# Performance work log

Measured on AMD Instinct MI355X. Metric: run time of the kernel, lower is better.

## Reference

```python
import jax, jax.numpy as jnp
from jax import lax

D_MODEL = 1024
BATCH = 8
SEQ = 2048
DEPTH = 4
DEC_BATCH = 32
DEC_SEQ = 32
PAST_LEN = 1024

CHUNK = 64
WINDOW = 128
WIN_CHUNKS = WINDOW // CHUNK
HEAD_DIM = 64
N_HEADS = D_MODEL // HEAD_DIM
N_KV_HEADS = 4
GROUP = N_HEADS // N_KV_HEADS
Q_DIM = N_HEADS * HEAD_DIM
KV_DIM = N_KV_HEADS * HEAD_DIM
CONV_DIM = D_MODEL
CONV_WIDTH = 3
N_MEM = 256
MEM_HEADS = 4
MEM_HEAD_DIM = 64
MEM_DIM = MEM_HEADS * MEM_HEAD_DIM
D_FF = 4 * D_MODEL
EPS = 1e-6
ATTN_SCALE = HEAD_DIM ** -0.5
MEM_SCALE = MEM_HEAD_DIM ** -0.5
IN_COLS = Q_DIM + 2 * KV_DIM + 3 * CONV_DIM + 2 * D_MODEL
SPLITS = (Q_DIM, Q_DIM + KV_DIM, Q_DIM + 2 * KV_DIM, Q_DIM + 2 * KV_DIM + CONV_DIM,
          Q_DIM + 2 * KV_DIM + 2 * CONV_DIM, Q_DIM + 2 * KV_DIM + 3 * CONV_DIM,
          Q_DIM + 2 * KV_DIM + 3 * CONV_DIM + D_MODEL)


def rms_norm(x, g):
    xf = x.astype(jnp.float32)
    y = xf * lax.rsqrt(jnp.mean(xf * xf, axis=-1, keepdims=True) + EPS)
    return (y * g.astype(jnp.float32)).astype(x.dtype)


def alibi_slopes():
    return jnp.exp2(-8.0 * jnp.arange(1, N_HEADS + 1, dtype=jnp.float32) / N_HEADS)


def sink_softmax(s, sink):
    m = jnp.maximum(jnp.max(s, axis=-1, keepdims=True), sink)
    p = jnp.exp(s - m)
    return p / (jnp.sum(p, axis=-1, keepdims=True) + jnp.exp(sink - m))


def window_attn_prompt(q, k, v, sink):
    B, S = q.shape[0], q.shape[1]
    nb = S // CHUNK
    J = (WIN_CHUNKS + 1) * CHUNK
    pad = ((0, 0), (WIN_CHUNKS * CHUNK, 0), (0, 0), (0, 0))
    kp = jnp.pad(k, pad).reshape(B, nb + WIN_CHUNKS, CHUNK, N_KV_HEADS, HEAD_DIM)
    vp = jnp.pad(v, pad).reshape(B, nb + WIN_CHUNKS, CHUNK, N_KV_HEADS, HEAD_DIM)
    kb = jnp.concatenate([kp[:, j:j + nb] for j in range(WIN_CHUNKS + 1)], axis=2)
    vb = jnp.concatenate([vp[:, j:j + nb] for j in range(WIN_CHUNKS + 1)], axis=2)
    qb = q.reshape(B, nb, CHUNK, N_KV_HEADS, GROUP, HEAD_DIM)
    s = jnp.einsum('bnqkgd,bnjkd->bnkgqj', qb, kb, preferred_element_type=jnp.float32) * ATTN_SCALE
    qpos = jnp.arange(S, dtype=jnp.int32).reshape(nb, CHUNK)
    kpos = (jnp.arange(nb, dtype=jnp.int32)[:, None] - WIN_CHUNKS) * CHUNK + jnp.arange(J, dtype=jnp.int32)[None, :]
    dist = jnp.abs(qpos[:, :, None] - kpos[:, None, :]).astype(jnp.float32)
    slopes = alibi_slopes().reshape(N_KV_HEADS, GROUP)
    bias = -slopes[None, None, :, :, None, None] * dist[None, :, None, None, :, :]
    valid = (kpos >= 0)[None, :, None, None, None, :]
    s = jnp.where(valid, s + bias, jnp.finfo(jnp.float32).min)
    sk = sink.astype(jnp.float32).reshape(N_KV_HEADS, GROUP)[None, None, :, :, None, None]
    p = sink_softmax(s, sk)
    o = jnp.einsum('bnkgqj,bnjkd->bnqkgd', p.astype(v.dtype), vb)
    return o.reshape(B, S, Q_DIM)


def window_attn_sample(q, k_new, v_new, k_cache, v_cache, sink):
    Bd, n = q.shape[0], q.shape[1]
    rows = k_cache.shape[1]
    kk = jnp.concatenate([k_cache, k_new], axis=1)
    vv = jnp.concatenate([v_cache, v_new], axis=1)
    qg = q.reshape(Bd, n, N_KV_HEADS, GROUP, HEAD_DIM)
    s = jnp.einsum('bqkgd,bjkd->bkgqj', qg, kk, preferred_element_type=jnp.float32) * ATTN_SCALE
    qpos = PAST_LEN + jnp.arange(n, dtype=jnp.int32)
    kpos = PAST_LEN - rows + jnp.arange(rows + n, dtype=jnp.int32)
    dist = jnp.abs(qpos[:, None] - kpos[None, :]).astype(jnp.float32)
    slopes = alibi_slopes().reshape(N_KV_HEADS, GROUP)
    s = s - slopes[None, :, :, None, None] * dist[None, None, None]
    sk = sink.astype(jnp.float32).reshape(N_KV_HEADS, GROUP)[None, :, :, None, None]
    p = sink_softmax(s, sk)
    o = jnp.einsum('bkgqj,bjkd->bqkgd', p.astype(vv.dtype), vv)
    return o.reshape(Bd, n, Q_DIM)


def memory_kv(mem, g_mem, w_ckv):
    kv = rms_norm(mem, g_mem) @ w_ckv
    mk, mv = jnp.split(kv, 2, axis=-1)
    B = mem.shape[0]
    return (mk.reshape(B, N_MEM, MEM_HEADS, MEM_HEAD_DIM), mv.reshape(B, N_MEM, MEM_HEADS, MEM_HEAD_DIM))


def trunk_layer(x, attn_core, conv_left, mem_k, mem_v, g_mix, w_in, conv_w, w_attn_out, w_conv_out,
                w_mix_out, g_cross, w_cq, w_co, g_mlp, w_up, w_down):
    B, n = x.shape[0], x.shape[1]
    h = rms_norm(x, g_mix)
    z = h @ w_in
    q, k, v, ch, cb, cc, ga, gb = jnp.split(z, SPLITS, axis=-1)
    q = q.reshape(B, n, N_HEADS, HEAD_DIM)
    k = k.reshape(B, n, N_KV_HEADS, HEAD_DIM)
    v = v.reshape(B, n, N_KV_HEADS, HEAD_DIM)
    a = attn_core(q, k, v) @ w_attn_out
    u = cc * ch
    up = jnp.concatenate([conv_left, u], axis=1)
    conv = up[:, 0:n] * conv_w[0]
    for j in range(1, CONV_WIDTH):
        conv = conv + up[:, j:j + n] * conv_w[j]
    bo = (cb * conv) @ w_conv_out
    x = x + (jax.nn.sigmoid(ga) * a + jax.nn.sigmoid(gb) * bo) @ w_mix_out
    hc = rms_norm(x, g_cross)
    cq = (hc @ w_cq).reshape(B, n, MEM_HEADS, MEM_HEAD_DIM)
    s = jnp.einsum('bqhd,bmhd->bhqm', cq, mem_k, preferred_element_type=jnp.float32) * MEM_SCALE
    p = jax.nn.softmax(s, axis=-1)
    co = jnp.einsum('bhqm,bmhd->bqhd', p.astype(mem_v.dtype), mem_v).reshape(B, n, MEM_DIM)
    x = x + co @ w_co
    hm = rms_norm(x, g_mlp)
    x = x + jnp.square(jax.nn.relu(hm @ w_up)) @ w_down
    return x, k, v, up[:, -(CONV_WIDTH - 1):]


def setup_inputs(seed: int = 0) -> dict:
    key = jax.random.key(seed)
    ks = jax.random.split(key, 24)
    f32 = jnp.float32
    win_rows = min(WINDOW, PAST_LEN)

    def nrm(k, shape, scale):
        return jax.random.normal(k, shape, f32) * scale

    def gain(k, shape):
        return 1.0 + 0.05 * jax.random.normal(k, shape, f32)

    return {
        'x_prompt': nrm(ks[0], (BATCH, SEQ, D_MODEL), 1.0),
        'x_sample': nrm(ks[1], (DEC_BATCH, DEC_SEQ, D_MODEL), 1.0),
        'mem_prompt': nrm(ks[2], (BATCH, N_MEM, D_MODEL), 1.0),
        'cache_attn_k': nrm(ks[3], (DEPTH, DEC_BATCH, win_rows, N_KV_HEADS, HEAD_DIM), 1.0),
        'cache_attn_v': nrm(ks[4], (DEPTH, DEC_BATCH, win_rows, N_KV_HEADS, HEAD_DIM), 1.0),
        'state_conv': nrm(ks[5], (DEPTH, DEC_BATCH, CONV_WIDTH - 1, CONV_DIM), 1.0),
        'cache_mem_k': nrm(ks[6], (DEPTH, DEC_BATCH, N_MEM, MEM_HEADS, MEM_HEAD_DIM), 1.0),
        'cache_mem_v': nrm(ks[7], (DEPTH, DEC_BATCH, N_MEM, MEM_HEADS, MEM_HEAD_DIM), 1.0),
        'norm_mix_g': gain(ks[8], (DEPTH, D_MODEL)),
        'w_in': nrm(ks[9], (DEPTH, D_MODEL, IN_COLS), D_MODEL ** -0.5),
        'conv_w': nrm(ks[10], (DEPTH, CONV_WIDTH, CONV_DIM), CONV_WIDTH ** -0.5),
        'attn_sink': nrm(ks[11], (DEPTH, N_HEADS), 0.5),
        'w_attn_out': nrm(ks[12], (DEPTH, Q_DIM, D_MODEL), Q_DIM ** -0.5),
        'w_conv_out': nrm(ks[13], (DEPTH, CONV_DIM, D_MODEL), CONV_DIM ** -0.5),
        'w_mix_out': nrm(ks[14], (DEPTH, D_MODEL, D_MODEL), D_MODEL ** -0.5),
        'norm_cross_g': gain(ks[15], (DEPTH, D_MODEL)),
        'norm_mem_g': gain(ks[16], (DEPTH, D_MODEL)),
        'w_cq': nrm(ks[17], (DEPTH, D_MODEL, MEM_DIM), D_MODEL ** -0.5),
        'w_ckv': nrm(ks[18], (DEPTH, D_MODEL, 2 * MEM_DIM), D_MODEL ** -0.5),
        'w_co': nrm(ks[19], (DEPTH, MEM_DIM, D_MODEL), MEM_DIM ** -0.5),
        'norm_mlp_g': gain(ks[20], (DEPTH, D_MODEL)),
        'w_up': nrm(ks[21], (DEPTH, D_MODEL, D_FF), D_MODEL ** -0.5),
        'w_down': nrm(ks[22], (DEPTH, D_FF, D_MODEL), 0.5 * D_FF ** -0.5),
        'norm_final_g': gain(ks[23], (D_MODEL,)),
    }


def reference(x_prompt, x_sample, mem_prompt, cache_attn_k, cache_attn_v, state_conv, cache_mem_k, cache_mem_v,
              norm_mix_g, w_in, conv_w, attn_sink, w_attn_out, w_conv_out, w_mix_out, norm_cross_g, norm_mem_g,
              w_cq, w_ckv, w_co, norm_mlp_g, w_up, w_down, norm_final_g):
    xp = x_prompt
    xs = x_sample
    prompt_rows = min(WINDOW, xp.shape[1])
    kp_l, vp_l, cp_l, mkp_l, mvp_l = [], [], [], [], []
    ks_l, vs_l, cs_l = [], [], []
    for l in range(DEPTH):
        sink = attn_sink[l]
        shared = (norm_mix_g[l], w_in[l], conv_w[l], w_attn_out[l], w_conv_out[l], w_mix_out[l],
                  norm_cross_g[l], w_cq[l], w_co[l], norm_mlp_g[l], w_up[l], w_down[l])
        mk, mv = memory_kv(mem_prompt, norm_mem_g[l], w_ckv[l])
        zero_left = jnp.zeros((xp.shape[0], CONV_WIDTH - 1, CONV_DIM), xp.dtype)
        xp, kp, vp, cpst = trunk_layer(xp, lambda q, k, v: window_attn_prompt(q, k, v, sink),
                                       zero_left, mk, mv, *shared)
        kp_l.append(kp[:, -prompt_rows:])
        vp_l.append(vp[:, -prompt_rows:])
        cp_l.append(cpst)
        mkp_l.append(mk)
        mvp_l.append(mv)
        kc, vc = cache_attn_k[l], cache_attn_v[l]
        xs, kn, vn, csst = trunk_layer(xs, lambda q, k, v: window_attn_sample(q, k, v, kc, vc, sink),
                                       state_conv[l], cache_mem_k[l], cache_mem_v[l], *shared)
        ks_l.append(kn)
        vs_l.append(vn)
        cs_l.append(csst)
    y_prompt = rms_norm(xp, norm_final_g)
    y_sample = rms_norm(xs, norm_final_g)
    return (y_prompt, y_sample,
            jnp.stack(kp_l), jnp.stack(vp_l), jnp.stack(cp_l), jnp.stack(mkp_l), jnp.stack(mvp_l),
            jnp.stack(ks_l), jnp.stack(vs_l), jnp.stack(cs_l))
```

## Files before the change

kernel.hip:

```cpp
#include <hip/hip_runtime.h>
#include <hip/hip_cooperative_groups.h>
#include <cstdio>
#include <cstdint>
namespace cg = cooperative_groups;
namespace pg8 {
#define PG8_LAS __attribute__((address_space(3)))
typedef unsigned short bf16_t;
typedef short bf16x8 __attribute__((ext_vector_type(8)));
typedef float f32x4 __attribute__((ext_vector_type(4)));
typedef unsigned u32x4 __attribute__((ext_vector_type(4)));
constexpr int BM = 256, BK = 64, HALF = 128, HTB = HALF * BK * 2  , STAGE_BYTES = 8 * HTB, NXCD = 8, WGM = 8;

__host__ __device__ __forceinline__ int lds_byte(int r, int c) { const int st = (r >> 4) * 2 + (c >> 5), rr = r & 15, cc = c & 31, ob = rr * 64 + cc * 2; return st * 1024 + (ob ^ (((ob >> 9) & 1) << 5)); }
__host__ __device__ __forceinline__ void stage_rc(int b, int& R, int& C) { const int st = b / 1024, sb = b % 1024, swz = sb ^ (((sb >> 9) & 1) << 5); R = (st >> 1) * 16 + swz / 64; C = (st & 1) * 32 + (swz % 64) / 2; }
__host__ __device__ __forceinline__ int perm32(int rho) { const int n = rho >> 4, i = rho & 15; return 8 * (i >> 2) + 4 * n + (i & 3); }

struct Unit { int pm, pn; };
struct Gemm { const bf16_t* A; const bf16_t* Bt; int M, N, K; };

struct StaticOrder {
    int nM, nN, nwg, G, c;
    __host__ __device__ void init(int M, int N, int G_, int c_) { nM = M / BM; nN = N / BM; nwg = nM * nN; G = G_; c = c_; }
    __host__ __device__ bool next(int i, Unit& u) const {
        const long L = (long)i * G + c; if (L >= nwg) return false;
        int wgid = (int)L; { const int q = nwg / NXCD, r = nwg % NXCD, xcd = wgid % NXCD, off = wgid / NXCD; wgid = (xcd < r ? xcd * (q + 1) : r * (q + 1) + (xcd - r) * q) + off; }
        const int nig = WGM * nN, gid = wgid / nig, fm = gid * WGM, gsz = (nM - fm) < WGM ? (nM - fm) : WGM;
        u.pm = fm + ((wgid % nig) % gsz); u.pn = (wgid % nig) / gsz; return true;
    }
    __device__ __forceinline__ void a_ready(const Unit&) const {}
    __device__ __forceinline__ void done(const Unit&) const {}
};

template <class Epi, class Sched, bool ALIGN_EPI = false, bool SP2 = false>
__device__ __forceinline__ void gemm_phase(PG8_LAS unsigned char* lds, const Gemm g, const Sched& S, const Epi& E) {
    int tid_l = threadIdx.x; asm volatile("" : "+v"(tid_l)); const int tid = tid_l, wid = __builtin_amdgcn_readfirstlane(tid >> 6), lane = tid & 63, wr = wid >> 2, wc = wid & 3, fr = lane & 15, fq = lane >> 4;
    const int K = g.K, nt = K / BK;
    unsigned voffA[2], voffB[2];
#pragma unroll
    for (int i = 0; i < 2; ++i) { int R, C; stage_rc(tid * 16 + i * 8192, R, C); const int Rb = Epi::PERM ? ((R & ~31) + perm32(R & 31)) : R;
        voffA[i] = (unsigned)(R * K + C) * 2u; voffB[i] = (unsigned)(Rb * K + C) * 2u; }
    const size_t kstep = (size_t)(BK * 2);
    const size_t hstep = (size_t)HALF * K * 2;
    const size_t tstep = 2 * hstep;
    const unsigned ldsw = (unsigned)wid * 1024u;
    const int aoff = lds_byte(wr * 64 + fr, fq * 8), boff = lds_byte(wc * 32 + fr, fq * 8);
#define PG8_SA(b, h) (((b) * 2 + (h)) * HTB)
#define PG8_SB(b, h) ((4 + (b) * 2 + (h)) * HTB)
#define PG8_STAGE(bufoff, gbase, voff) do { _Pragma("unroll") for (int _i = 0; _i < 2; ++_i) \
        __builtin_amdgcn_global_load_lds((const unsigned*)((const char*)(gbase) + (voff)[_i]), (PG8_LAS unsigned*)(lds + (bufoff) + ldsw + _i * 8192), 16, 0, 0); } while (0)
#define PG8_LDA(dst, b, h) do { _Pragma("unroll") for (int m = 0; m < 4; ++m) _Pragma("unroll") for (int k = 0; k < 2; ++k) dst[m][k] = *(const PG8_LAS bf16x8*)(lds + PG8_SA(b, h) + aoff + m * 2048 + k * 1024); } while (0)
#define PG8_LDB(dst, b, h) do { _Pragma("unroll") for (int n = 0; n < 2; ++n) _Pragma("unroll") for (int k = 0; k < 2; ++k) dst[n][k] = *(const PG8_LAS bf16x8*)(lds + PG8_SB(b, h) + boff + n * 2048 + k * 1024); } while (0)
#define PG8_MMA(ai, bj, At, Bt) do { __builtin_amdgcn_s_setprio(1); _Pragma("unroll") for (int m = 0; m < 4; ++m) _Pragma("unroll") for (int n = 0; n < 2; ++n) _Pragma("unroll") for (int k = 0; k < 2; ++k) \
        acc[ai][bj][m][n] = __builtin_amdgcn_mfma_f32_16x16x32_bf16(Bt[n][k], At[m][k], acc[ai][bj][m][n], 0, 0, 0); __builtin_amdgcn_s_setprio(0); } while (0)
#define PG8_WAIT_V(n) asm volatile("s_waitcnt vmcnt(" #n ")" ::: "memory")
#define PG8_WAIT_L(n) asm volatile("s_waitcnt lgkmcnt(" #n ")" ::: "memory")
#define PG8_BAR __builtin_amdgcn_s_barrier()
#define PG8_SCHED __builtin_amdgcn_sched_barrier(0)
    Unit cur, nxt; int ui = 0;
    if (!S.next(0, cur)) return;
    f32x4 acc[2][2][4][2];
#pragma unroll
    for (int a = 0; a < 2; ++a)
#pragma unroll
        for (int b = 0; b < 2; ++b)
#pragma unroll
            for (int m = 0; m < 4; ++m)
#pragma unroll
                for (int n = 0; n < 2; ++n) acc[a][b][m][n] = (f32x4){0.f, 0.f, 0.f, 0.f};
    bf16x8 At[4][2], B0[2][2], B1[2][2];
    const char* cA = (const char*)g.A + (size_t)cur.pm * tstep; const char* cB = (const char*)g.Bt + (size_t)cur.pn * tstep;
    S.a_ready(cur);
    if constexpr (SP2) {
        PG8_STAGE(PG8_SB(0, 0), cB, voffB); PG8_STAGE(PG8_SB(0, 1), cB + hstep, voffB); PG8_STAGE(PG8_SA(0, 0), cA, voffA); PG8_STAGE(PG8_SA(0, 1), cA + hstep, voffA);
        if (wr == 1) PG8_BAR;
        PG8_WAIT_V(2); PG8_BAR;
        PG8_STAGE(PG8_SB(1, 0), cB + kstep, voffB); PG8_STAGE(PG8_SA(1, 0), cA + kstep, voffA); PG8_STAGE(PG8_SB(1, 1), cB + hstep + kstep, voffB);
        PG8_WAIT_V(6); PG8_BAR;
    } else {
        PG8_STAGE(PG8_SB(0, 0), cB, voffB); PG8_STAGE(PG8_SA(0, 0), cA, voffA); PG8_STAGE(PG8_SB(0, 1), cB + hstep, voffB); PG8_STAGE(PG8_SA(0, 1), cA + hstep, voffA);
        if (wr == 1) PG8_BAR;
        PG8_WAIT_V(4); PG8_BAR;
        PG8_STAGE(PG8_SB(1, 0), cB + kstep, voffB); PG8_STAGE(PG8_SA(1, 0), cA + kstep, voffA); PG8_STAGE(PG8_SB(1, 1), cB + hstep + kstep, voffB);
        PG8_WAIT_V(6); PG8_BAR;
    }
    for (;;) {
        const bool has_next = S.next(ui + 1, nxt);
        const char* nA = has_next ? (const char*)g.A + (size_t)nxt.pm * tstep : cA; const char* nB = has_next ? (const char*)g.Bt + (size_t)nxt.pn * tstep : cB;
        for (int t = 0; t < nt; t += 2) {
            const bool last = (t == nt - 2);
            const char* a1 = cA + (size_t)(t + 1) * kstep;
            const char* a2 = last ? nA : cA + (size_t)(t + 2) * kstep; const char* b2 = last ? nB : cB + (size_t)(t + 2) * kstep;
            const char* a3 = a2 + kstep; const char* b3 = b2 + kstep;
            if (last && has_next) S.a_ready(nxt);
            if constexpr (SP2) {
            PG8_LDB(B0, 0, 0); PG8_LDB(B1, 0, 1); PG8_SCHED; PG8_LDA(At, 0, 0); PG8_STAGE(PG8_SA(1, 1), a1 + hstep, voffA);
            PG8_WAIT_V(8); PG8_WAIT_L(0); PG8_BAR; PG8_MMA(0, 0, At, B0); PG8_MMA(0, 1, At, B1); PG8_BAR; PG8_SCHED;
            PG8_LDA(At, 0, 1); PG8_STAGE(PG8_SB(0, 0), b2, voffB); PG8_STAGE(PG8_SB(0, 1), b2 + hstep, voffB); PG8_STAGE(PG8_SA(0, 0), a2, voffA);
            PG8_WAIT_V(8); PG8_WAIT_L(0); PG8_BAR; PG8_MMA(1, 0, At, B0); PG8_MMA(1, 1, At, B1); PG8_BAR; PG8_SCHED;
            PG8_LDB(B0, 1, 0); PG8_LDB(B1, 1, 1); PG8_SCHED; PG8_LDA(At, 1, 0); PG8_STAGE(PG8_SA(0, 1), a2 + hstep, voffA);
            PG8_WAIT_V(8); PG8_WAIT_L(0); PG8_BAR; PG8_MMA(0, 0, At, B0); PG8_MMA(0, 1, At, B1); PG8_BAR; PG8_SCHED;
            PG8_LDA(At, 1, 1); PG8_STAGE(PG8_SB(1, 0), b3, voffB); PG8_STAGE(PG8_SB(1, 1), b3 + hstep, voffB); PG8_STAGE(PG8_SA(1, 0), a3, voffA);
            PG8_WAIT_V(8); PG8_WAIT_L(0); PG8_BAR; PG8_MMA(1, 0, At, B0); PG8_MMA(1, 1, At, B1); PG8_BAR; PG8_SCHED;
            } else {
            PG8_LDB(B0, 0, 0); PG8_SCHED; PG8_LDA(At, 0, 0); PG8_STAGE(PG8_SA(1, 1), a1 + hstep, voffA);
            PG8_WAIT_L(8); PG8_BAR; PG8_WAIT_L(0); PG8_MMA(0, 0, At, B0); PG8_BAR; PG8_SCHED;
            PG8_LDB(B1, 0, 1); PG8_STAGE(PG8_SB(0, 0), b2, voffB);
            PG8_BAR; PG8_WAIT_L(0); PG8_MMA(0, 1, At, B1); PG8_BAR;
            PG8_LDA(At, 0, 1); PG8_STAGE(PG8_SA(0, 0), a2, voffA);
            PG8_BAR; PG8_WAIT_L(0); PG8_MMA(1, 0, At, B0); PG8_BAR; PG8_SCHED;
            PG8_STAGE(PG8_SB(0, 1), b2 + hstep, voffB);
            PG8_WAIT_V(6); PG8_BAR; PG8_MMA(1, 1, At, B1); PG8_BAR;
            PG8_LDB(B0, 1, 0); PG8_SCHED; PG8_LDA(At, 1, 0); PG8_STAGE(PG8_SA(0, 1), a2 + hstep, voffA);
            PG8_WAIT_L(8); PG8_BAR; PG8_WAIT_L(0); PG8_MMA(0, 0, At, B0); PG8_BAR; PG8_SCHED;
            PG8_LDB(B1, 1, 1); PG8_STAGE(PG8_SB(1, 0), b3, voffB);
            PG8_BAR; PG8_WAIT_L(0); PG8_MMA(0, 1, At, B1); PG8_BAR;
            PG8_LDA(At, 1, 1); PG8_STAGE(PG8_SA(1, 0), a3, voffA);
            PG8_BAR; PG8_WAIT_L(0); PG8_MMA(1, 0, At, B0); PG8_BAR; PG8_SCHED;
            PG8_STAGE(PG8_SB(1, 1), b3 + hstep, voffB);
            PG8_WAIT_V(6); PG8_BAR; PG8_MMA(1, 1, At, B1); PG8_BAR;
            }
        }
        if constexpr (ALIGN_EPI) { if (wr == 0) PG8_BAR; }
        if constexpr (!Epi::AFTER_DRAIN) { E(acc, cur, wr, wc, fr, fq); S.done(cur); }
        if (!has_next) break;
#pragma unroll
        for (int a = 0; a < 2; ++a)
#pragma unroll
            for (int b = 0; b < 2; ++b)
#pragma unroll
                for (int m = 0; m < 4; ++m)
#pragma unroll
                    for (int n = 0; n < 2; ++n) acc[a][b][m][n] = (f32x4){0.f, 0.f, 0.f, 0.f};
        cur = nxt; cA = nA; cB = nB; ++ui;
        if constexpr (ALIGN_EPI) { if (wr == 1) PG8_BAR; }
    }
    PG8_WAIT_V(0);
    if constexpr (!ALIGN_EPI) { if (wr == 0) PG8_BAR; }
    PG8_BAR;
    if constexpr (Epi::AFTER_DRAIN) { E.fused(acc, cur, wr, wc, fr, fq, lds, wid, lane); S.done(cur); }
#undef PG8_SA
#undef PG8_SB
#undef PG8_STAGE
#undef PG8_LDA
#undef PG8_LDB
#undef PG8_MMA
#undef PG8_WAIT_V
#undef PG8_WAIT_L
#undef PG8_BAR
#undef PG8_SCHED
}
}

#define LAS __attribute__((address_space(3)))
typedef unsigned short bf16_t;
typedef short bf16x8 __attribute__((ext_vector_type(8)));
typedef short s16x4 __attribute__((ext_vector_type(4)));
typedef float f32x4 __attribute__((ext_vector_type(4)));
typedef float f32x16 __attribute__((ext_vector_type(16)));
typedef unsigned u32x4 __attribute__((ext_vector_type(4)));
typedef unsigned u32x2 __attribute__((ext_vector_type(2)));
typedef float f32x2_t __attribute__((ext_vector_type(2)));
typedef __bf16 bf16x2_t __attribute__((ext_vector_type(2)));

constexpr int DM = 1024, MP = 16384, MS = 1024, MT = MP + MS, NIN = 6656, FF = 4096, DEPTH = 4;
constexpr int SEQ = 2048, NB = 8, DB = 32, DSQ = 32;
constexpr float EPS = 1e-6f;
constexpr float LOG2E = 1.4426950408889634f;
constexpr size_t MiB = 1u << 20;
constexpr size_t WO_IN = 0, WO_AO = WO_IN + (size_t)NIN * DM, WO_CV = WO_AO + (size_t)DM * DM, WO_MIX = WO_CV + (size_t)DM * DM,
                 WO_CQ = WO_MIX + (size_t)DM * DM, WO_CKV = WO_CQ + (size_t)256 * DM, WO_CO = WO_CKV + (size_t)512 * DM,
                 WO_UP = WO_CO + (size_t)DM * 256, WO_DN = WO_UP + (size_t)FF * DM, W_LAYER = WO_DN + (size_t)DM * FF;
constexpr size_t WS_W = 1 * MiB, WS_XB = 150 * MiB, WS_SSQ = 184 * MiB, WS_MEMN = 186 * MiB, WS_MKV = 190 * MiB, WS_CQ = 198 * MiB, WS_CO = 207 * MiB,
                 WS_ZQ = 216 * MiB, WS_ZKV = 250 * MiB, WS_ZCH = 267 * MiB, WS_ZCB = 301 * MiB, WS_ZCC = 335 * MiB, WS_ZGA = 369 * MiB, WS_ZGB = 403 * MiB, WS_END = 437 * MiB;
constexpr size_t WS_HID = WS_ZQ;
static_assert(WS_W + W_LAYER * 2 * DEPTH <= WS_XB, "weights fit");
static_assert(WS_HID + (size_t)MT * FF * 2 <= WS_ZGA, "hid overlay");
constexpr size_t O_Y = 0, O_KP = 17825792, O_VP = 18874368, O_CP = 19922944, O_MKP = 19988480, O_MVP = 22085632, O_KS = 24182784, O_VS = 25231360, O_CS = 26279936;

__device__ __forceinline__ unsigned cvtpk(float lo, float hi) { f32x2_t v = {lo, hi}; bf16x2_t b = __builtin_convertvector(v, bf16x2_t); return __builtin_bit_cast(unsigned, b); }
__device__ __forceinline__ float bf2f(unsigned short b) { return __uint_as_float(((unsigned)b) << 16); }
__device__ __forceinline__ float bflo(unsigned w) { return __uint_as_float(w << 16); }
__device__ __forceinline__ float bfhi(unsigned w) { return __uint_as_float(w & 0xffff0000u); }
__device__ __forceinline__ float sigmoidf_(float x) { return __builtin_amdgcn_rcpf(1.0f + __builtin_amdgcn_exp2f(-x * LOG2E)); }
__device__ __forceinline__ float wave_sum(float v) {
#pragma unroll
// ... 58 lines not shown
    }
};
struct EpiGate1 {
    static constexpr bool PERM = true, AFTER_DRAIN = false;
    bf16_t* zga;
    __device__ __forceinline__ void operator()(const acc_t& acc, const pg8::Unit& u, int wr, int wc, int fr0, int fq0) const {
        int fr = fr0, fq = fq0; asm volatile("" : "+v"(fr), "+v"(fq));
        const int colw = u.pn * 256 + wc * 32 + 8 * fq;
#pragma unroll
        for (int ai = 0; ai < 2; ++ai) {
            u32x4 gw[4][2];
#pragma unroll
            for (int m = 0; m < 4; ++m)
#pragma unroll
                for (int bj = 0; bj < 2; ++bj) gw[m][bj] = *(const u32x4*)(zga + (size_t)(u.pm * 256 + ai * 128 + wr * 64 + m * 16 + fr) * 1024 + colw + bj * 128);
#pragma unroll
            for (int m = 0; m < 4; ++m)
#pragma unroll
                for (int bj = 0; bj < 2; ++bj) {
                    f32x4 g0, g1; unpack8(gw[m][bj], g0, g1);
                    f32x4 v0 = acc[ai][bj][m][0], v1 = acc[ai][bj][m][1];
#pragma unroll
                    for (int e = 0; e < 4; ++e) { v0[e] *= sigmoidf_(g0[e]); v1[e] *= sigmoidf_(g1[e]); }
                    *(u32x4*)(zga + (size_t)(u.pm * 256 + ai * 128 + wr * 64 + m * 16 + fr) * 1024 + colw + bj * 128) = pack8(v0, v1);
                }
        }
    }
};
struct EpiGate2 {
    static constexpr bool PERM = true, AFTER_DRAIN = false;
    bf16_t* zga; const bf16_t* zgb;
    __device__ __forceinline__ void operator()(const acc_t& acc, const pg8::Unit& u, int wr, int wc, int fr0, int fq0) const {
        int fr = fr0, fq = fq0; asm volatile("" : "+v"(fr), "+v"(fq));
        const int colw = u.pn * 256 + wc * 32 + 8 * fq;
#pragma unroll
        for (int ai = 0; ai < 2; ++ai) {
            u32x4 tw[4][2], gw[4][2];
#pragma unroll
            for (int m = 0; m < 4; ++m)
#pragma unroll
                for (int bj = 0; bj < 2; ++bj) { const size_t off = (size_t)(u.pm * 256 + ai * 128 + wr * 64 + m * 16 + fr) * 1024 + colw + bj * 128;
                    tw[m][bj] = *(const u32x4*)(zga + off); gw[m][bj] = *(const u32x4*)(zgb + off); }
#pragma unroll
            for (int m = 0; m < 4; ++m)
#pragma unroll
                for (int bj = 0; bj < 2; ++bj) {
                    const size_t off = (size_t)(u.pm * 256 + ai * 128 + wr * 64 + m * 16 + fr) * 1024 + colw + bj * 128;
                    f32x4 t0, t1, g0, g1; unpack8(tw[m][bj], t0, t1); unpack8(gw[m][bj], g0, g1);
                    f32x4 v0 = acc[ai][bj][m][0], v1 = acc[ai][bj][m][1];
#pragma unroll
                    for (int e = 0; e < 4; ++e) { v0[e] = t0[e] + v0[e] * sigmoidf_(g0[e]); v1[e] = t1[e] + v1[e] * sigmoidf_(g1[e]); }
                    *(u32x4*)(zga + off) = pack8(v0, v1);
                }
        }
    }
};
template <bool SCALE> struct EpiResidT {
    static constexpr bool PERM = true, AFTER_DRAIN = false;
    float* x; bf16_t* xb; float* ssq; const float* ssq_in;
    __device__ __forceinline__ void operator()(const acc_t& acc, const pg8::Unit& u, int wr, int wc, int fr0, int fq0) const {
        int fr = fr0, fq = fq0; asm volatile("" : "+v"(fr), "+v"(fq));
        const int colw = u.pn * 256 + wc * 32 + 8 * fq;
#pragma unroll
        for (int ai = 0; ai < 2; ++ai) {
            u32x4 xr[4][2]; float rs2[4];
#pragma unroll
            for (int m = 0; m < 4; ++m) {
                const int row = u.pm * 256 + ai * 128 + wr * 64 + m * 16 + fr;
#pragma unroll
                for (int bj = 0; bj < 2; ++bj) xr[m][bj] = *(const u32x4*)(xb + (size_t)row * 1024 + colw + bj * 128);
                if (SCALE) { const float r_ = row_rstd_q(ssq_in, row, fq); rs2[m] = r_ * r_; } else rs2[m] = 1.f;
            }
#pragma unroll
            for (int m = 0; m < 4; ++m) {
                const int row = u.pm * 256 + ai * 128 + wr * 64 + m * 16 + fr;
                float sq = 0.f;
#pragma unroll
                for (int bj = 0; bj < 2; ++bj) {
                    const size_t off = (size_t)row * 1024 + colw + bj * 128;
                    f32x4 x0, x1; unpack8(xr[m][bj], x0, x1);
                    const f32x4 v0 = SCALE ? x0 + acc[ai][bj][m][0] * rs2[m] : x0 + acc[ai][bj][m][0],
                                v1 = SCALE ? x1 + acc[ai][bj][m][1] * rs2[m] : x1 + acc[ai][bj][m][1];
                    *(u32x4*)(xb + off) = pack8(v0, v1);
                    sq += (v0[0] * v0[0] + v0[1] * v0[1]) + (v0[2] * v0[2] + v0[3] * v0[3]) + (v1[0] * v1[0] + v1[1] * v1[1]) + (v1[2] * v1[2] + v1[3] * v1[3]);
                }
                sq += __shfl_xor(sq, 16); sq += __shfl_xor(sq, 32);
                if (fq == 0) ssq[(size_t)row * 16 + u.pn * 4 + wc] = sq;
            }
        }
    }
};
template <int ACT> struct EpiScale {
    static constexpr bool PERM = true, AFTER_DRAIN = false;
    bf16_t* o; int ldc; const float* ssq;
    __device__ __forceinline__ void operator()(const acc_t& acc, const pg8::Unit& u, int wr, int wc, int fr0, int fq0) const {
        int fr = fr0, fq = fq0; asm volatile("" : "+v"(fr), "+v"(fq));
        const int colw = u.pn * 256 + wc * 32 + 8 * fq;
        float rsv[2][4];
#pragma unroll
        EPI_LOOP_ROWS rsv[ai][m] = row_rstd_q(ssq, u.pm * 256 + ai * 128 + wr * 64 + m * 16 + fr, fq);
#pragma unroll
        EPI_LOOP_ROWS {
            const int row = u.pm * 256 + ai * 128 + wr * 64 + m * 16 + fr;
            const float rs = rsv[ai][m];
#pragma unroll
            for (int bj = 0; bj < 2; ++bj) {
// ... 510 lines not shown
    asm volatile("s_waitcnt vmcnt(0)" ::: "memory");
    __syncthreads();
    if (threadIdx.x == 0) {
        unsigned* bar = b.bar; const unsigned bx = xb_xcc_id();
        __builtin_amdgcn_s_waitcnt(0);
        unsigned nloc = b.st[0], nx = b.st[1];
        if (nloc == 0u) { xcd_barrier_complete(bar, bx, nloc, nx); b.st[0] = nloc; b.st[1] = nx; }
        const unsigned old = xb_add(&bar[XB_XSUB(bx)], 1u);
        const unsigned gen = old / nloc;
        if (old + 1u == (gen + 1u) * nloc) {
            __builtin_amdgcn_fence(__ATOMIC_RELEASE, "agent");
            asm volatile("s_waitcnt vmcnt(0)" ::: "memory");
            const unsigned og = xb_add(&bar[XB_TOP], 1u);
            const unsigned tg = og / nx;
            if (og + 1u == (tg + 1u) * nx) xb_add(&bar[XB_TOPGEN], 1u);
            else XB_SPIN(xb_ld(&bar[XB_TOPGEN]) == tg, bar);
            __builtin_amdgcn_fence(__ATOMIC_ACQUIRE, "agent");
            xb_add(&bar[XB_XGEN(bx)], 1u);
            asm volatile("s_waitcnt vmcnt(0)" ::: "memory");
        } else {
            XB_SPIN(xb_ld(&bar[XB_XGEN(bx)]) == gen, bar);
            __builtin_amdgcn_fence(__ATOMIC_ACQUIRE, "agent");
            asm volatile("s_waitcnt vmcnt(0)" ::: "memory");
        }
    }
    __syncthreads();
}

constexpr int RING_BYTES = 131072, LDS_BYTES = 132096;
struct Args { const float* in[24]; float* out; unsigned char* ws; };

#define GEMM_PHASE(EpiT, E, A_, Bt_, M_, N_, K_, CIDX) do { int k_ = (K_); asm volatile("" : "+s"(k_)); pg8::Gemm g_{(const pg8::bf16_t*)(A_), (const pg8::bf16_t*)(Bt_), (M_), (N_), k_}; pg8::StaticOrder S_; S_.init((M_), (N_), G, (CIDX)); \
    pg8::gemm_phase<EpiT, pg8::StaticOrder, true, true>(lds, g_, S_, (E)); } while (0)

#define STILES(NT, LGN, A_, Bt_, K_, F_) STILES_(4, NT, LGN, A_, Bt_, K_, F_)
#define STILES_(KCH, NT, LGN, A_, Bt_, K_, F_) do { int ts_ = threadIdx.x, kk_ = (K_); asm volatile("" : "+v"(ts_)); asm volatile("" : "+s"(kk_)); \
    for (int t_ = bid; t_ < (NT); t_ += G) sgemm_tile<KCH>(lds, (A_), (Bt_), kk_, MP + (t_ >> (LGN)) * 64, (t_ & ((1 << (LGN)) - 1)) * 64, ts_, (F_)); } while (0)

constexpr int I_IN = 16 * (NIN / 32), I_SQ = 16 * 32, I_CQ = 16 * 8, I_CKV = 16 * 16, I_CO = 4 * 32, I_UP = 16 * 128, I_DN = 64 * 32;
constexpr int I_LAYER = I_IN + 3 * I_SQ + I_CQ + I_CKV + I_CO + I_UP + I_DN;
__device__ __forceinline__ void convert_weights(const Args& a, bf16_t* WT, LAS unsigned char* lds, int l, int nitems, int gw, int NGW, int wave, int lane) {
    LAS float* scr = (LAS float*)(lds + wave * 16384);
    bf16_t* wl = WT + (size_t)l * W_LAYER;
    for (int it = gw; it < nitems; it += NGW) {
        int r = it; { int ln = lane; asm volatile("" : "+v"(ln)); lane = ln; }
        if (r < I_IN) { transpose_item<true>(a.in[9] + (size_t)l * DM * NIN, DM, NIN, a.in[8] + l * DM, wl + WO_IN, scr, r, lane); continue; } r -= I_IN;
        if (r < I_SQ) { transpose_item(a.in[12] + (size_t)l * DM * DM, DM, DM, nullptr, wl + WO_AO, scr, r, lane); continue; } r -= I_SQ;
        if (r < I_SQ) { transpose_item(a.in[13] + (size_t)l * DM * DM, DM, DM, nullptr, wl + WO_CV, scr, r, lane); continue; } r -= I_SQ;
        if (r < I_SQ) { transpose_item(a.in[14] + (size_t)l * DM * DM, DM, DM, nullptr, wl + WO_MIX, scr, r, lane); continue; } r -= I_SQ;
        if (r < I_CQ) { transpose_item(a.in[17] + (size_t)l * DM * 256, DM, 256, a.in[15] + l * DM, wl + WO_CQ, scr, r, lane); continue; } r -= I_CQ;
        if (r < I_CO) { transpose_item(a.in[19] + (size_t)l * 256 * DM, 256, DM, nullptr, wl + WO_CO, scr, r, lane); continue; } r -= I_CO;
        if (r < I_UP) { transpose_item(a.in[21] + (size_t)l * DM * FF, DM, FF, a.in[20] + l * DM, wl + WO_UP, scr, r, lane); continue; } r -= I_UP;
        if (r < I_DN) { transpose_item(a.in[22] + (size_t)l * FF * DM, FF, DM, nullptr, wl + WO_DN, scr, r, lane); continue; } r -= I_DN;
        transpose_item(a.in[18] + (size_t)l * DM * 512, DM, 512, a.in[16] + l * DM, wl + WO_CKV, scr, r, lane);
    }
}

__global__ void __launch_bounds__(512, 2) fwd_mega(Args a) {
    extern __shared__ __attribute__((aligned(16))) unsigned char lds_raw[];
    cg::grid_group grid = cg::this_grid();
    LAS unsigned char* lds = (LAS unsigned char*)lds_raw;
    const int tid = threadIdx.x, lane = tid & 63, wave = __builtin_amdgcn_readfirstlane(tid >> 6);
    const int G = gridDim.x, bid = blockIdx.x;
    unsigned char* ws = a.ws; float* out = a.out;
    bf16_t* XB = (bf16_t*)(ws + WS_XB); float* SSQ = (float*)(ws + WS_SSQ); bf16_t* MEMN = (bf16_t*)(ws + WS_MEMN); bf16_t* MKV = (bf16_t*)(ws + WS_MKV);
    bf16_t* CQ = (bf16_t*)(ws + WS_CQ); bf16_t* CO = (bf16_t*)(ws + WS_CO);
    bf16_t* ZQ = (bf16_t*)(ws + WS_ZQ); bf16_t* ZKV = (bf16_t*)(ws + WS_ZKV); bf16_t* ZCH = (bf16_t*)(ws + WS_ZCH); bf16_t* ZCB = (bf16_t*)(ws + WS_ZCB);
    bf16_t* ZCC = (bf16_t*)(ws + WS_ZCC); bf16_t* ZGA = (bf16_t*)(ws + WS_ZGA); bf16_t* ZGB = (bf16_t*)(ws + WS_ZGB); bf16_t* HID = (bf16_t*)(ws + WS_HID);
    bf16_t* WT = (bf16_t*)(ws + WS_W);
    float* X = out + O_Y;
    volatile LAS unsigned* MISC = (volatile LAS unsigned*)(lds + RING_BYTES);
    if (tid < 64) MISC[tid] = 0u;
    __syncthreads();
    XcdBarrier bar = xcd_barrier_post((unsigned*)ws + 1024, MISC + 8);
#define SEAM() xcd_barrier(bar)

    {
        const int gw = bid * 8 + wave, NGW = G * 8;
        convert_weights(a, WT, lds, 0, I_LAYER, gw, NGW, wave, lane);
        for (int m = gw; m < MT + 2048; m += 2 * NGW) {
            const int mB = m + NGW; const bool hasB = mB < MT + 2048; const int mb = hasB ? mB : m;
            const float* srcA = m < MP ? a.in[0] + (size_t)m * DM : m < MT ? a.in[1] + (size_t)(m - MP) * DM : a.in[2] + (size_t)(m - MT) * DM;
            const float* srcB = mb < MP ? a.in[0] + (size_t)mb * DM : mb < MT ? a.in[1] + (size_t)(mb - MP) * DM : a.in[2] + (size_t)(mb - MT) * DM;
            bf16_t* dA = m < MT ? XB + (size_t)m * DM : MEMN + (size_t)(m - MT) * DM; bf16_t* dB = mb < MT ? XB + (size_t)mb * DM : MEMN + (size_t)(mb - MT) * DM;
            row_prep2(srcA, nullptr, dA, m < MT ? SSQ + (size_t)m * 16 : nullptr, m >= MT,
                      srcB, nullptr, dB, mb < MT ? SSQ + (size_t)mb * 16 : nullptr, mb >= MT, hasB, lane);
        }
    }
    if (a.ws == nullptr) grid.sync();
    SEAM();

    float* SSQ1 = (float*)(ws + WS_ZGA - 2 * MiB);
    int si = 0;
#define SQ(i_) ((i_) ? SSQ1 : SSQ)
    for (int l = 0; l < DEPTH; ++l) {
        const bf16_t* wl = WT + (size_t)l * W_LAYER;
        {
            EpiZ E{ZQ, ZKV, ZCH, ZCB, ZCC, ZGA, ZGB, SQ(si), out + O_KP + (size_t)l * NB * 128 * 256, out + O_VP + (size_t)l * NB * 128 * 256,
                   out + O_KS + (size_t)l * DB * DSQ * 256, out + O_VS + (size_t)l * DB * DSQ * 256};
            { int c1 = bid; asm volatile("" : "+s"(c1)); GEMM_PHASE(EpiZ, E, XB, wl + WO_IN, MT, NIN, DM, c1); }
        }
        SEAM();
        {
            int t2 = threadIdx.x; asm volatile("" : "+v"(t2));
            for (int half = 0; half < 2; ++half) {
                if (((half ^ bid) & 1) == 0) swa_phase(l, lds, ZQ, ZKV, a.in[3], a.in[4], a.in[11], t2, bid, G);
                else {
                    for (int wi = G - 1 - bid; wi < MT / 64; wi += G)
                        conv_item(wi, ZCH, ZCB, ZCC, a.in[10] + (size_t)l * 3 * DM, a.in[5] + (size_t)l * DB * 2 * DM, out + O_CP + (size_t)l * NB * 2 * DM, out + O_CS + (size_t)l * DB * 2 * DM, t2);
                }
            }
        }
        SEAM();
        {
            EpiGate1 E1{ZGA}; GEMM_PHASE(EpiGate1, E1, ZQ, wl + WO_AO, MP, DM, DM, bid);
            EpiGate2 E2{ZGA, ZGB}; GEMM_PHASE(EpiGate2, E2, ZCB, wl + WO_CV, MP, DM, DM, bid);
            { int ts_ = threadIdx.x, kk_ = DM; asm volatile("" : "+v"(ts_)); asm volatile("" : "+s"(kk_));
              for (int t_ = bid; t_ < 256; t_ += G) sgemm_tile_gate2(lds, ZQ, wl + WO_AO, ZCB, wl + WO_CV, kk_, MP + (t_ >> 4) * 64, (t_ & 15) * 64, ts_, ZGA, ZGB); }
        }
        SEAM();
        {
            EpiResidT<false> E{X, XB, SQ(si ^ 1), nullptr}; GEMM_PHASE(EpiResidT<false>, E, ZGA, wl + WO_MIX, MP, DM, DM, bid); SResid F{X, XB, SQ(si ^ 1), nullptr}; STILES(256, 4, ZGA, wl + WO_MIX, DM, F); si ^= 1;
        }
        SEAM();
        {
            EpiScale<0> E{CQ, 256, SQ(si)}; GEMM_PHASE(EpiScale<0>, E, XB, wl + WO_CQ, MT, 256, DM, bid);
            {
                EpiMemKV EM{MKV + (size_t)l * 2048 * 512, out + O_MKP + (size_t)l * 2048 * 256, out + O_MVP + (size_t)l * 2048 * 256};
                GEMM_PHASE(EpiMemKV, EM, MEMN, wl + WO_CKV, 2048, 512, DM, (bid + G - 68) % G);
            }
            if (bid >= 84 && l + 1 < DEPTH) convert_weights(a, WT, lds, l + 1, I_LAYER, (bid - 84) * 8 + wave, (G - 84) * 8, wave, lane);
        }
        SEAM();
        {
            int t6 = threadIdx.x; asm volatile("" : "+v"(t6));
            xa_phase(l, lds, CQ, CO, MKV + (size_t)l * 2048 * 512, a.in[6], a.in[7], t6, bid, G);
        }
        SEAM();
        {
            EpiResidT<false> E{X, XB, SQ(si ^ 1), nullptr}; GEMM_PHASE(EpiResidT<false>, E, CO, wl + WO_CO, MP, DM, 256, bid); SResid F{X, XB, SQ(si ^ 1), nullptr}; STILES_(1, 256, 4, CO, wl + WO_CO, 256, F); si ^= 1;
        }
        SEAM();
        {
            EpiRelu2 E{HID, FF}; GEMM_PHASE(EpiRelu2, E, XB, wl + WO_UP, MT, FF, DM, bid);
        }
        SEAM();
        {
            EpiResidT<true> E{X, XB, SQ(si ^ 1), SQ(si)}; GEMM_PHASE(EpiResidT<true>, E, HID, wl + WO_DN, MP, DM, FF, bid); SResid F{X, XB, SQ(si ^ 1), SQ(si)}; STILES(256, 4, HID, wl + WO_DN, FF, F); si ^= 1;
        }
        SEAM();
    }
    {
        const float* gf = a.in[23];
        int tf = threadIdx.x; asm volatile("" : "+v"(tf)); const int lane = tf & 63, wave = tf >> 6;
        const f32x4* gr = (const f32x4*)gf + lane * 4;
        const f32x4 h0 = gr[0], h1 = gr[1], h2 = gr[2], h3 = gr[3];
        for (int m = bid * 8 + wave; m < MT; m += G * 16) {
            const int m2 = m + G * 8; const bool has2 = m2 < MT; const int mb = has2 ? m2 : m;
            const float rsa = row_rstd(SQ(si), m), rsb = row_rstd(SQ(si), mb);
            const u32x4* pa = (const u32x4*)(XB + (size_t)m * DM) + lane * 2; const u32x4* pb = (const u32x4*)(XB + (size_t)mb * DM) + lane * 2;
            const u32x4 wa0 = pa[0], wa1 = pa[1], wb0 = pb[0], wb1 = pb[1];
            f32x4 a0, a1, a2, a3, b0, b1, b2, b3; unpack8(wa0, a0, a1); unpack8(wa1, a2, a3); unpack8(wb0, b0, b1); unpack8(wb1, b2, b3);
            f32x4* ya = (f32x4*)(X + (size_t)m * DM) + lane * 4; f32x4* yb = (f32x4*)(X + (size_t)mb * DM) + lane * 4;
            ya[0] = a0 * rsa * h0; ya[1] = a1 * rsa * h1; ya[2] = a2 * rsa * h2; ya[3] = a3 * rsa * h3;
            if (has2) { yb[0] = b0 * rsb * h0; yb[1] = b1 * rsb * h1; yb[2] = b2 * rsb * h2; yb[3] = b3 * rsb * h3; }
        }
    }
}

extern "C" void kernel_launch(void* const* d_in, const int* in_sizes, int n_in, void* d_out, int out_size, void* d_ws, size_t ws_size, hipStream_t stream) {
    static int grid = 0;
    if (grid == 0) {
        int dev = 0, cus = 0, per_cu = 0;
        hipGetDevice(&dev);
        hipDeviceGetAttribute(&cus, hipDeviceAttributeMultiprocessorCount, dev);
        hipFuncSetAttribute((const void*)fwd_mega, hipFuncAttributeMaxDynamicSharedMemorySize, LDS_BYTES);
        hipOccupancyMaxActiveBlocksPerMultiprocessor(&per_cu, (const void*)fwd_mega, 512, LDS_BYTES);
        if (per_cu < 1) per_cu = 1;
        grid = cus * per_cu;
        if (ws_size < WS_END) fprintf(stderr, "kernel_launch: workspace too small: %zu < %zu\n", ws_size, (size_t)WS_END);
        (void)hipGetLastError();
    }
    hipMemsetAsync(d_ws, 0, 65536, stream);
    Args a{};
// ... 7 lines not shown
```

Measured before the change: 3.449 ms.

## Chain gate GEMM pair in one accumulator and hoist memory-KV projections to layer zero

The two gate GEMMs (attention-out and conv-out) become one paired schedule. The second half accumulates into the same registers after the first half's epilogue pre-scales the partial sum by the ratio of the two sigmoid gates. This removes one read-modify-write of the gated buffer and the separate epilogue pass. The memory K/V projection for all four layers is moved into the layer-0 input-projection phase, with all CKV weights converted up front, so later layers drop that GEMM and free more blocks for weight conversion. The rescaling through exp/rcp ratios changes numerics and could overflow for extreme gate values. Putting four layers of memory-KV work into layer 0 also lengthens that phase.

```diff
diff --git a/kernel.hip b/kernel.hip
--- a/kernel.hip
+++ b/kernel.hip
@@ -15,8 +15,10 @@
 __host__ __device__ __forceinline__ void stage_rc(int b, int& R, int& C) { const int st = b / 1024, sb = b % 1024, swz = sb ^ (((sb >> 9) & 1) << 5); R = (st >> 1) * 16 + swz / 64; C = (st & 1) * 32 + (swz % 64) / 2; }
 __host__ __device__ __forceinline__ int perm32(int rho) { const int n = rho >> 4, i = rho & 15; return 8 * (i >> 2) + 4 * n + (i & 3); }
 
-struct Unit { int pm, pn; };
-struct Gemm { const bf16_t* A; const bf16_t* Bt; int M, N, K; };
+struct Unit { int pm, pn, half; };
+struct Gemm { const bf16_t* A; const bf16_t* Bt; int M, N, K; const bf16_t* A2 = nullptr; const bf16_t* Bt2 = nullptr; };
+template <class E, class = void> struct epi_chain_t { static constexpr bool v = false; };
+template <class E> struct epi_chain_t<E, decltype((void)E::CHAIN)> { static constexpr bool v = E::CHAIN; };
 
 struct StaticOrder {
     int nM, nN, nwg, G, c;
@@ -30,7 +32,13 @@
     __device__ __forceinline__ void a_ready(const Unit&) const {}
     __device__ __forceinline__ void done(const Unit&) const {}
 };
-
+struct PairOrder {
+    StaticOrder S;
+    __host__ __device__ void init(int M, int N, int G_, int c_) { S.init(M, N, G_, c_); }
+    __host__ __device__ bool next(int i, Unit& u) const { if (!S.next(i >> 1, u)) return false; u.half = i & 1; return true; }
+    __device__ __forceinline__ void a_ready(const Unit&) const {}
+    __device__ __forceinline__ void done(const Unit&) const {}
+};
 template <class Epi, class Sched, bool ALIGN_EPI = false, bool SP2 = false>
 __device__ __forceinline__ void gemm_phase(PG8_LAS unsigned char* lds, const Gemm g, const Sched& S, const Epi& E) {
     int tid_l = threadIdx.x; asm volatile("" : "+v"(tid_l)); const int tid = tid_l, wid = __builtin_amdgcn_readfirstlane(tid >> 6), lane = tid & 63, wr = wid >> 2, wc = wid & 3, fr = lane & 15, fq = lane >> 4;
@@ -68,7 +76,9 @@
 #pragma unroll
                 for (int n = 0; n < 2; ++n) acc[a][b][m][n] = (f32x4){0.f, 0.f, 0.f, 0.f};
     bf16x8 At[4][2], B0[2][2], B1[2][2];
+    constexpr bool CH = epi_chain_t<Epi>::v;
     const char* cA = (const char*)g.A + (size_t)cur.pm * tstep; const char* cB = (const char*)g.Bt + (size_t)cur.pn * tstep;
+    if constexpr (CH) { if (cur.half) { cA = (const char*)g.A2 + (size_t)cur.pm * tstep; cB = (const char*)g.Bt2 + (size_t)cur.pn * tstep; } }
     S.a_ready(cur);
     if constexpr (SP2) {
         PG8_STAGE(PG8_SB(0, 0), cB, voffB); PG8_STAGE(PG8_SB(0, 1), cB + hstep, voffB); PG8_STAGE(PG8_SA(0, 0), cA, voffA); PG8_STAGE(PG8_SA(0, 1), cA + hstep, voffA);
@@ -86,6 +96,7 @@
     for (;;) {
         const bool has_next = S.next(ui + 1, nxt);
         const char* nA = has_next ? (const char*)g.A + (size_t)nxt.pm * tstep : cA; const char* nB = has_next ? (const char*)g.Bt + (size_t)nxt.pn * tstep : cB;
+        if constexpr (CH) { if (has_next && nxt.half) { nA = (const char*)g.A2 + (size_t)nxt.pm * tstep; nB = (const char*)g.Bt2 + (size_t)nxt.pn * tstep; } }
         for (int t = 0; t < nt; t += 2) {
             const bool last = (t == nt - 2);
             const char* a1 = cA + (size_t)(t + 1) * kstep;
@@ -123,6 +134,7 @@
         if constexpr (ALIGN_EPI) { if (wr == 0) PG8_BAR; }
         if constexpr (!Epi::AFTER_DRAIN) { E(acc, cur, wr, wc, fr, fq); S.done(cur); }
         if (!has_next) break;
+        if (!(CH && cur.half == 0)) {
 #pragma unroll
         for (int a = 0; a < 2; ++a)
 #pragma unroll
@@ -131,6 +143,7 @@
                 for (int m = 0; m < 4; ++m)
 #pragma unroll
                     for (int n = 0; n < 2; ++n) acc[a][b][m][n] = (f32x4){0.f, 0.f, 0.f, 0.f};
+        }
         cur = nxt; cA = nA; cB = nB; ++ui;
         if constexpr (ALIGN_EPI) { if (wr == 1) PG8_BAR; }
     }
@@ -295,6 +308,55 @@
                     for (int e = 0; e < 4; ++e) { v0[e] = t0[e] + v0[e] * sigmoidf_(g0[e]); v1[e] = t1[e] + v1[e] * sigmoidf_(g1[e]); }
                     *(u32x4*)(zga + off) = pack8(v0, v1);
                 }
+        }
+    }
+};
+struct EpiGatePair {
+    static constexpr bool PERM = true, AFTER_DRAIN = false, CHAIN = true;
+    bf16_t* zga; const bf16_t* zgb;
+    __device__ __forceinline__ void operator()(f32x4 (&acc)[2][2][4][2], const pg8::Unit& u, int wr, int wc, int fr0, int fq0) const {
+        int fr = fr0, fq = fq0; asm volatile("" : "+v"(fr), "+v"(fq));
+        const int colw = u.pn * 256 + wc * 32 + 8 * fq;
+        if (u.half == 0) {
+#pragma unroll
+            for (int ai = 0; ai < 2; ++ai) {
+                u32x4 aw[4][2], gw[4][2];
+#pragma unroll
+                for (int m = 0; m < 4; ++m)
+#pragma unroll
+                    for (int bj = 0; bj < 2; ++bj) { const size_t off = (size_t)(u.pm * 256 + ai * 128 + wr * 64 + m * 16 + fr) * 1024 + colw + bj * 128;
+                        aw[m][bj] = *(const u32x4*)(zga + off); gw[m][bj] = *(const u32x4*)(zgb + off); }
+#pragma unroll
+                for (int m = 0; m < 4; ++m)
+#pragma unroll
+                    for (int bj = 0; bj < 2; ++bj) {
+                        f32x4 a0, a1, g0, g1; unpack8(aw[m][bj], a0, a1); unpack8(gw[m][bj], g0, g1);
+#pragma unroll
+                        for (int e = 0; e < 4; ++e) {
+                            acc[ai][bj][m][0][e] *= (1.0f + __builtin_amdgcn_exp2f(-g0[e] * LOG2E)) * __builtin_amdgcn_rcpf(1.0f + __builtin_amdgcn_exp2f(-a0[e] * LOG2E));
+                            acc[ai][bj][m][1][e] *= (1.0f + __builtin_amdgcn_exp2f(-g1[e] * LOG2E)) * __builtin_amdgcn_rcpf(1.0f + __builtin_amdgcn_exp2f(-a1[e] * LOG2E));
+                        }
+                    }
+            }
+        } else {
+#pragma unroll
+            for (int ai = 0; ai < 2; ++ai) {
+                u32x4 gw[4][2];
+#pragma unroll
+                for (int m = 0; m < 4; ++m)
+#pragma unroll
+                    for (int bj = 0; bj < 2; ++bj) gw[m][bj] = *(const u32x4*)(zgb + (size_t)(u.pm * 256 + ai * 128 + wr * 64 + m * 16 + fr) * 1024 + colw + bj * 128);
+#pragma unroll
+                for (int m = 0; m < 4; ++m)
+#pragma unroll
+                    for (int bj = 0; bj < 2; ++bj) {
+                        f32x4 g0, g1; unpack8(gw[m][bj], g0, g1);
+                        f32x4 v0 = acc[ai][bj][m][0], v1 = acc[ai][bj][m][1];
+#pragma unroll
+                        for (int e = 0; e < 4; ++e) { v0[e] *= sigmoidf_(g0[e]); v1[e] *= sigmoidf_(g1[e]); }
+                        *(u32x4*)(zga + (size_t)(u.pm * 256 + ai * 128 + wr * 64 + m * 16 + fr) * 1024 + colw + bj * 128) = pack8(v0, v1);
+                    }
+            }
         }
     }
 };
@@ -911,7 +973,8 @@
         if (r < I_CO) { transpose_item(a.in[19] + (size_t)l * 256 * DM, 256, DM, nullptr, wl + WO_CO, scr, r, lane); continue; } r -= I_CO;
         if (r < I_UP) { transpose_item(a.in[21] + (size_t)l * DM * FF, DM, FF, a.in[20] + l * DM, wl + WO_UP, scr, r, lane); continue; } r -= I_UP;
         if (r < I_DN) { transpose_item(a.in[22] + (size_t)l * FF * DM, FF, DM, nullptr, wl + WO_DN, scr, r, lane); continue; } r -= I_DN;
-        transpose_item(a.in[18] + (size_t)l * DM * 512, DM, 512, a.in[16] + l * DM, wl + WO_CKV, scr, r, lane);
+        const int ll = r / I_CKV; r -= ll * I_CKV;
+        transpose_item(a.in[18] + (size_t)ll * DM * 512, DM, 512, a.in[16] + ll * DM, WT + (size_t)ll * W_LAYER + WO_CKV, scr, r, lane);
     }
 }
 
@@ -936,7 +999,7 @@
 
     {
         const int gw = bid * 8 + wave, NGW = G * 8;
-        convert_weights(a, WT, lds, 0, I_LAYER, gw, NGW, wave, lane);
+        convert_weights(a, WT, lds, 0, I_LAYER + 3 * I_CKV, gw, NGW, wave, lane);
         for (int m = gw; m < MT + 2048; m += 2 * NGW) {
             const int mB = m + NGW; const bool hasB = mB < MT + 2048; const int mb = hasB ? mB : m;
             const float* srcA = m < MP ? a.in[0] + (size_t)m * DM : m < MT ? a.in[1] + (size_t)(m - MP) * DM : a.in[2] + (size_t)(m - MT) * DM;
@@ -958,6 +1021,12 @@
             EpiZ E{ZQ, ZKV, ZCH, ZCB, ZCC, ZGA, ZGB, SQ(si), out + O_KP + (size_t)l * NB * 128 * 256, out + O_VP + (size_t)l * NB * 128 * 256,
                    out + O_KS + (size_t)l * DB * DSQ * 256, out + O_VS + (size_t)l * DB * DSQ * 256};
             { int c1 = bid; asm volatile("" : "+s"(c1)); GEMM_PHASE(EpiZ, E, XB, wl + WO_IN, MT, NIN, DM, c1); }
+            if (l == 0) {
+                for (int ll = 0; ll < DEPTH; ++ll) {
+                    EpiMemKV EM{MKV + (size_t)ll * 2048 * 512, out + O_MKP + (size_t)ll * 2048 * 256, out + O_MVP + (size_t)ll * 2048 * 256};
+                    GEMM_PHASE(EpiMemKV, EM, MEMN, WT + (size_t)ll * W_LAYER + WO_CKV, 2048, 512, DM, (bid + G - 192 - 16 * ll) % G);
+                }
+            }
         }
         SEAM();
         {
@@ -972,8 +1041,10 @@
         }
         SEAM();
         {
-            EpiGate1 E1{ZGA}; GEMM_PHASE(EpiGate1, E1, ZQ, wl + WO_AO, MP, DM, DM, bid);
-            EpiGate2 E2{ZGA, ZGB}; GEMM_PHASE(EpiGate2, E2, ZCB, wl + WO_CV, MP, DM, DM, bid);
+            { int k_ = DM; asm volatile("" : "+s"(k_));
+              pg8::Gemm g_{(const pg8::bf16_t*)ZQ, (const pg8::bf16_t*)(wl + WO_AO), MP, DM, k_, (const pg8::bf16_t*)ZCB, (const pg8::bf16_t*)(wl + WO_CV)};
+              pg8::PairOrder S_; S_.init(MP, DM, G, bid); EpiGatePair EP{ZGA, ZGB};
+              pg8::gemm_phase<EpiGatePair, pg8::PairOrder, true, true>(lds, g_, S_, EP); }
             { int ts_ = threadIdx.x, kk_ = DM; asm volatile("" : "+v"(ts_)); asm volatile("" : "+s"(kk_));
               for (int t_ = bid; t_ < 256; t_ += G) sgemm_tile_gate2(lds, ZQ, wl + WO_AO, ZCB, wl + WO_CV, kk_, MP + (t_ >> 4) * 64, (t_ & 15) * 64, ts_, ZGA, ZGB); }
         }
@@ -984,11 +1055,7 @@
         SEAM();
         {
             EpiScale<0> E{CQ, 256, SQ(si)}; GEMM_PHASE(EpiScale<0>, E, XB, wl + WO_CQ, MT, 256, DM, bid);
-            {
-                EpiMemKV EM{MKV + (size_t)l * 2048 * 512, out + O_MKP + (size_t)l * 2048 * 256, out + O_MVP + (size_t)l * 2048 * 256};
-                GEMM_PHASE(EpiMemKV, EM, MEMN, wl + WO_CKV, 2048, 512, DM, (bid + G - 68) % G);
-            }
-            if (bid >= 84 && l + 1 < DEPTH) convert_weights(a, WT, lds, l + 1, I_LAYER, (bid - 84) * 8 + wave, (G - 84) * 8, wave, lane);
+            if (bid >= 68 && l + 1 < DEPTH) convert_weights(a, WT, lds, l + 1, I_LAYER - I_CKV, (bid - 68) * 8 + wave, (G - 68) * 8, wave, lane);
         }
         SEAM();
         {
```

Result: no change. 3.419 ms (median of 2 runs) (-0.9%).
